# Performance work log

Measured on AMD Instinct MI355X. Metric: run time of the kernel, lower is better.

Reference implementation:

```python
import math
import jax
import jax.numpy as jnp
from jax import lax

D_MODEL = 1024
BATCH = 8
SEQ = 2048
DEPTH = 2

CTX_LEN = 256
GRID_W = 64
EPS = 1e-6
N_MOD = 6
HEAD_DIM = 64
ATTN_WIDTH = D_MODEL // 2
N_HEADS = ATTN_WIDTH // HEAD_DIM
N_KV_HEADS = 2
Q_PER_KV = N_HEADS // N_KV_HEADS
ROPE_THETA = 10000.0
ATTN_BLOCK = 128
SSD_WIDTH = D_MODEL - ATTN_WIDTH
SSD_HEAD_DIM = 64
SSD_HEADS = SSD_WIDTH // SSD_HEAD_DIM
SSD_GROUPS = 2
HEADS_PER_GROUP = SSD_HEADS // SSD_GROUPS
D_STATE = 128
CONV_WIDTH = 5
SSD_CHUNK = 128
D_FF = -(-8 * D_MODEL // (3 * 256)) * 256
Q_DIM = N_HEADS * HEAD_DIM
KV_DIM = N_KV_HEADS * HEAD_DIM
BC_DIM = SSD_GROUPS * D_STATE
XBC_DIM = SSD_WIDTH + 2 * BC_DIM
IN_DIM = Q_DIM + 2 * KV_DIM + SSD_WIDTH + XBC_DIM + SSD_HEADS
IN_SPLITS = (Q_DIM, Q_DIM + KV_DIM, Q_DIM + 2 * KV_DIM, Q_DIM + 2 * KV_DIM + SSD_WIDTH,
             Q_DIM + 2 * KV_DIM + SSD_WIDTH + XBC_DIM)


def rmsnorm(x, w):
    xf = x.astype(jnp.float32)
    y = xf * lax.rsqrt(jnp.mean(xf * xf, axis=-1, keepdims=True) + EPS)
    return (y * w.astype(jnp.float32)).astype(x.dtype)


def axial_rope_tables(rows):
    row = jnp.repeat(jnp.arange(rows, dtype=jnp.float32), GRID_W)
    col = jnp.tile(jnp.arange(GRID_W, dtype=jnp.float32), rows)
    n_freq = HEAD_DIM // 4
    freqs = ROPE_THETA ** (-jnp.arange(n_freq, dtype=jnp.float32) / n_freq)
    ang = jnp.concatenate([row[:, None] * freqs, col[:, None] * freqs], axis=-1)
    return jnp.cos(ang), jnp.sin(ang)


def apply_rope(x, cos, sin):
    half = HEAD_DIM // 2
    x1, x2 = x[..., :half], x[..., half:]
    c = cos[None, :, None, :].astype(x.dtype)
    s = sin[None, :, None, :].astype(x.dtype)
    return jnp.concatenate([x1 * c - x2 * s, x1 * s + x2 * c], axis=-1)


def block_attention(q, k, v):
    b, n = q.shape[:2]
    nb = n // ATTN_BLOCK
    qb = q.reshape(b, nb, ATTN_BLOCK, N_KV_HEADS, Q_PER_KV, HEAD_DIM).transpose(1, 0, 2, 3, 4, 5)
    scale = HEAD_DIM ** -0.5

    def one_block(q_blk):
        s = jnp.einsum('bqkgd,bskd->bkgqs', q_blk, k).astype(jnp.float32) * scale
        p = jax.nn.softmax(s, axis=-1).astype(v.dtype)
        return jnp.einsum('bkgqs,bskd->bqkgd', p, v)

    o = lax.map(one_block, qb)
    return o.transpose(1, 0, 2, 3, 4, 5).reshape(b, n, N_HEADS * HEAD_DIM)


def depthwise_conv_silu(x, w, bias):
    y = lax.conv_general_dilated(
        x, w[:, None, :].astype(x.dtype), window_strides=(1,),
        padding=[(CONV_WIDTH // 2, CONV_WIDTH // 2)],
        dimension_numbers=('NWC', 'WIO', 'NWC'), feature_group_count=x.shape[-1])
    return jax.nn.silu(y + bias.astype(x.dtype))


def ssd_scan(x, dt, A, B, C, h0):
    b, L, H, P = x.shape
    nc = L // SSD_CHUNK
    f32 = jnp.float32
    Bh = jnp.repeat(B.astype(f32), HEADS_PER_GROUP, axis=2).reshape(b, nc, SSD_CHUNK, H, D_STATE)
    Ch = jnp.repeat(C.astype(f32), HEADS_PER_GROUP, axis=2).reshape(b, nc, SSD_CHUNK, H, D_STATE)
    xdt = (x.astype(f32) * dt[..., None]).reshape(b, nc, SSD_CHUNK, H, P)
    acum = jnp.cumsum((dt * A).reshape(b, nc, SSD_CHUNK, H), axis=2)
    lower = jnp.tril(jnp.ones((SSD_CHUNK, SSD_CHUNK), dtype=bool))[None, None, :, :, None]
    seg = acum[:, :, :, None, :] - acum[:, :, None, :, :]
    decay = jnp.exp(jnp.where(lower, seg, -jnp.inf))
    scores = jnp.einsum('bcihn,bcjhn->bcijh', Ch, Bh) * decay
    y_intra = jnp.einsum('bcijh,bcjhp->bcihp', scores, xdt)
    decay_to_end = jnp.exp(acum[:, :, -1:, :] - acum)
    chunk_states = jnp.einsum('bcjhn,bcjh,bcjhp->bchpn', Bh, decay_to_end, xdt)
    chunk_decay = jnp.exp(acum[:, :, -1, :])

    def step(h, inp):
        s_c, d_c = inp
        return h * d_c[:, :, None, None] + s_c, h

    h_final, h_in = lax.scan(step, h0, (chunk_states.transpose(1, 0, 2, 3, 4), chunk_decay.transpose(1, 0, 2)))
    h_in = h_in.transpose(1, 0, 2, 3, 4)
    y_inter = jnp.einsum('bcihn,bcih,bchpn->bcihp', Ch, jnp.exp(acum), h_in)
    return (y_intra + y_inter).reshape(b, L, H, P), h_final


def hybrid_mixer(h_lat, h_ctx, cos, sin, w_in, q_norm, k_norm, conv_w, conv_b, dt_bias_fwd, dt_bias_bwd,
                 a_log_fwd, a_log_bwd, d_skip, ssd_norm, w_out, with_ctx_out):
    b, n_lat, _ = h_lat.shape
    n_ctx = h_ctx.shape[1]
    f32 = jnp.float32
    q_l, k_l, v_l, z_l, xbc_l, dt_l = jnp.split(h_lat @ w_in, IN_SPLITS, axis=-1)
    q_c, k_c, v_c, z_c, xbc_c, dt_c = jnp.split(h_ctx @ w_in, IN_SPLITS, axis=-1)

    def heads(q, k, v, n):
        q = rmsnorm(q.reshape(b, n, N_HEADS, HEAD_DIM), q_norm)
        k = rmsnorm(k.reshape(b, n, N_KV_HEADS, HEAD_DIM), k_norm)
        return q, k, v.reshape(b, n, N_KV_HEADS, HEAD_DIM)

    q_l, k_l, v_l = heads(q_l, k_l, v_l, n_lat)
    q_c, k_c, v_c = heads(q_c, k_c, v_c, n_ctx)
    q_l = apply_rope(q_l, cos, sin)
    k_l = apply_rope(k_l, cos, sin)
    k_all = jnp.concatenate([k_c, k_l], axis=1)
    v_all = jnp.concatenate([v_c, v_l], axis=1)
    attn_l = block_attention(q_l, k_all, v_all)

    def ssd_inputs(xbc, n):
        xbc = depthwise_conv_silu(xbc, conv_w, conv_b)
        xs, Bs, Cs = jnp.split(xbc, (SSD_WIDTH, SSD_WIDTH + BC_DIM), axis=-1)
        return (xs.reshape(b, n, SSD_HEADS, SSD_HEAD_DIM), Bs.reshape(b, n, SSD_GROUPS, D_STATE),
                Cs.reshape(b, n, SSD_GROUPS, D_STATE))

    xs_l, B_l, C_l = ssd_inputs(xbc_l, n_lat)
    xs_c, B_c, C_c = ssd_inputs(xbc_c, n_ctx)
    ys_l, ys_c = [], []
    for dt_bias, a_log, reverse in ((dt_bias_fwd, a_log_fwd, False), (dt_bias_bwd, a_log_bwd, True)):
        A = -jnp.exp(a_log.astype(f32))
        d_l = jax.nn.softplus(dt_l.astype(f32) + dt_bias.astype(f32))
        d_c = jax.nn.softplus(dt_c.astype(f32) + dt_bias.astype(f32))
        flip = (lambda t: jnp.flip(t, axis=1)) if reverse else (lambda t: t)
        h0 = jnp.zeros((b, SSD_HEADS, SSD_HEAD_DIM, D_STATE), f32)
        y_c, h_ctx_final = ssd_scan(flip(xs_c), flip(d_c), A, flip(B_c), flip(C_c), h0)
        y_l, _ = ssd_scan(flip(xs_l), flip(d_l), A, flip(B_l), flip(C_l), h_ctx_final)
        ys_l.append(flip(y_l))
        ys_c.append(flip(y_c))

    def ssd_output(y, xs, z, n):
        y = (y + d_skip.astype(f32)[:, None] * xs.astype(f32)).astype(z.dtype).reshape(b, n, SSD_WIDTH)
        return rmsnorm(y * jax.nn.silu(z), ssd_norm)

    out_l = jnp.concatenate([attn_l, ssd_output(ys_l[0] + ys_l[1], xs_l, z_l, n_lat)], axis=-1) @ w_out
    if not with_ctx_out:
        return out_l, None
    attn_c = block_attention(q_c, k_c, v_c)
    out_c = jnp.concatenate([attn_c, ssd_output(ys_c[0] + ys_c[1], xs_c, z_c, n_ctx)], axis=-1) @ w_out
    return out_l, out_c


def swiglu(h, w_gate, w_up, w_down):
    return (jax.nn.silu(h @ w_gate) * (h @ w_up)) @ w_down


def setup_inputs(seed: int = 0) -> dict:
    key = jax.random.key(seed)
    ks = jax.random.split(key, 24)
    f32 = jnp.float32
    L = DEPTH

    def nrm(k, shape, scale):
        return jax.random.normal(k, shape, f32) * scale

    def gain(k, shape):
        return 1.0 + 0.05 * jax.random.normal(k, shape, f32)

    dt0 = jnp.exp(jax.random.uniform(ks[14], (L, 2, SSD_HEADS), f32, math.log(1e-3), math.log(1e-1)))
    dt_bias = dt0 + jnp.log(-jnp.expm1(-dt0))
    a_log = jnp.log(jax.random.uniform(ks[15], (L, 2, SSD_HEADS), f32, 1.0, 16.0))
    nk = jax.random.split(ks[6], 4)
    return {
        'x': nrm(ks[0], (BATCH, SEQ, D_MODEL), 1.0),
        'c': nrm(ks[1], (BATCH, D_MODEL), 1.0),
        'ctx': nrm(ks[2], (BATCH, CTX_LEN, D_MODEL), 1.0),
        'c_ctx': nrm(ks[3], (D_MODEL,), 1.0),
        'w_mod': nrm(ks[4], (L, D_MODEL, N_MOD * D_MODEL), 0.5 * D_MODEL ** -0.5),
        'b_mod': nrm(ks[5], (L, N_MOD * D_MODEL), 0.02),
        'norm_mix_pre': gain(nk[0], (L, D_MODEL)),
        'norm_mix_post': gain(nk[1], (L, D_MODEL)),
        'norm_ffn_pre': gain(nk[2], (L, D_MODEL)),
        'norm_ffn_post': gain(nk[3], (L, D_MODEL)),
        'w_in': nrm(ks[10], (L, D_MODEL, IN_DIM), D_MODEL ** -0.5),
        'q_norm': gain(ks[11], (L, HEAD_DIM)),
        'k_norm': gain(ks[12], (L, HEAD_DIM)),
        'conv_w': nrm(ks[13], (L, CONV_WIDTH, XBC_DIM), CONV_WIDTH ** -0.5),
        'conv_b': nrm(ks[16], (L, XBC_DIM), 0.02),
        'dt_bias_fwd': dt_bias[:, 0],
        'dt_bias_bwd': dt_bias[:, 1],
        'a_log_fwd': a_log[:, 0],
        'a_log_bwd': a_log[:, 1],
        'd_skip': 1.0 + 0.1 * jax.random.normal(ks[17], (L, SSD_HEADS), f32),
        'ssd_norm': gain(ks[18], (L, SSD_WIDTH)),
        'w_out': nrm(ks[19], (L, D_MODEL, D_MODEL), D_MODEL ** -0.5),
        'w_gate': nrm(ks[20], (L, D_MODEL, D_FF), D_MODEL ** -0.5),
        'w_up': nrm(ks[21], (L, D_MODEL, D_FF), D_MODEL ** -0.5),
        'w_down': nrm(ks[22], (L, D_FF, D_MODEL), D_FF ** -0.5),
    }


def reference(x, c, ctx, c_ctx, w_mod, b_mod, norm_mix_pre, norm_mix_post, norm_ffn_pre, norm_ffn_post,
              w_in, q_norm, k_norm, conv_w, conv_b, dt_bias_fwd, dt_bias_bwd, a_log_fwd, a_log_bwd, d_skip,
              ssd_norm, w_out, w_gate, w_up, w_down):
    n_lat = x.shape[1]
    rows = n_lat // GRID_W
    cos, sin = axial_rope_tables(rows)
# ... rest of the reference not shown
```

## Files before the change

### kernel.hip

```cpp
#include <hip/hip_runtime.h>
#include <hip/hip_cooperative_groups.h>
#include <hip/hip_bf16.h>
#include <cstdio>
#include <cstdint>
#include <cmath>
namespace cg = cooperative_groups;
#ifndef PHM
#define PHM 0xffff
#endif
#ifndef REPM
#define REPM 0
#endif
namespace pg8 {
#define PG8_LAS __attribute__((address_space(3)))
typedef unsigned short bf16_t;
typedef short bf16x8 __attribute__((ext_vector_type(8)));
typedef float f32x4 __attribute__((ext_vector_type(4)));
typedef unsigned u32x4 __attribute__((ext_vector_type(4)));
constexpr int BM = 256, BK = 64, HALF = 128, HTB = HALF * BK * 2  , STAGE_BYTES = 8 * HTB, NXCD = 8, WGM = 8;

__host__ __device__ __forceinline__ int lds_byte(int r, int c) { const int st = (r >> 4) * 2 + (c >> 5), rr = r & 15, cc = c & 31, ob = rr * 64 + cc * 2; return st * 1024 + (ob ^ (((ob >> 9) & 1) << 5)); }
__host__ __device__ __forceinline__ void stage_rc(int b, int& R, int& C) { const int st = b / 1024, sb = b % 1024, swz = sb ^ (((sb >> 9) & 1) << 5); R = (st >> 1) * 16 + swz / 64; C = (st & 1) * 32 + (swz % 64) / 2; }
__host__ __device__ __forceinline__ int perm32(int rho) { const int n = rho >> 4, i = rho & 15; return 8 * (i >> 2) + 4 * n + (i & 3); }

// ... 443 lines not shown
constexpr int DMODEL = 1024, NBATCH = 8, SEQ = 2048, CTXL = 256, DEPTH = 2;
constexpr int NLAT = NBATCH * SEQ, NCTX = NBATCH * CTXL, MALL = NLAT + NCTX;
constexpr int DFF = 2816, INDIM = 2312, NIN = 2304, P2W = 1792, KVLEN = CTXL + SEQ;
constexpr int NCHUNK = MALL / 128;
constexpr float EPS = 1e-6f;
constexpr float QSCALE = 0.125f * 1.4426950408889634f;
constexpr size_t al256(size_t x) { return (x + 255) & ~(size_t)255; }
constexpr size_t O_CTL = 0, CTL_BYTES = 32768, CTL_PANEL = 16384;
constexpr size_t O_MOD = CTL_BYTES;
constexpr size_t O_DTRAW = O_MOD + al256((size_t)DEPTH * 9 * 6144 * 4);
constexpr size_t O_DTF = O_DTRAW + al256((size_t)MALL * 8 * 4);
constexpr size_t O_DTB = O_DTF + al256((size_t)MALL * 8 * 4);
constexpr size_t O_CD = O_DTB + al256((size_t)MALL * 8 * 4);
constexpr size_t O_W = O_CD + al256((size_t)2 * NCHUNK * 8 * 4);
constexpr size_t WL_IN = 0, WL_OUT = WL_IN + (size_t)NIN * 1024 * 2, WL_GU = WL_OUT + (size_t)1024 * 1024 * 2, WL_D = WL_GU + (size_t)2 * DFF * 1024 * 2, WL_SIZE = WL_D + (size_t)1024 * DFF * 2;
constexpr size_t O_XC = O_W + DEPTH * WL_SIZE;
constexpr size_t O_H = O_XC + (size_t)NCTX * 1024 * 4;
constexpr size_t O_P2 = O_H + (size_t)MALL * 1024 * 2;
constexpr size_t O_Y = O_P2 + (size_t)MALL * P2W * 2;
constexpr size_t O_KN = O_Y + (size_t)MALL * 1024 * 2;
constexpr size_t O_VN = O_KN + (size_t)NBATCH * KVLEN * 128 * 2;
constexpr size_t O_XT = O_VN + (size_t)NBATCH * KVLEN * 128 * 2;
constexpr size_t O_BT = O_XT + (size_t)512 * MALL * 2;
constexpr size_t O_BM = O_BT + (size_t)256 * MALL * 2;
constexpr size_t O_CM = O_BM + (size_t)MALL * 256 * 2;
constexpr size_t O_END = O_CM + (size_t)MALL * 256 * 2;
constexpr size_t O_XS = O_END;
constexpr size_t O_END2 = O_XS + (size_t)NLAT * 4 * 4;
constexpr size_t O_ACT = O_P2;
static_assert(O_ACT + (size_t)MALL * DFF * 2 <= O_KN, "ACT overlay");
static_assert(O_END2 <= ((size_t)256 << 20), "workspace");
static_assert((size_t)2 * NCHUNK * 8 * 64 * 128 * 2 <= (size_t)MALL * 1024 * 2, "S overlay");
constexpr int LDS_BYTES = 147456, RING_BYTES = 131072;

typedef unsigned short bf16;
typedef unsigned v4u __attribute__((ext_vector_type(4)));
typedef unsigned v2u __attribute__((ext_vector_type(2)));
typedef float f32x4 __attribute__((ext_vector_type(4)));
typedef float f32x16 __attribute__((ext_vector_type(16)));
typedef short bf16x8 __attribute__((ext_vector_type(8)));
typedef short s16x4 __attribute__((ext_vector_type(4)));

__device__ __forceinline__ unsigned f2bf(float f) { unsigned u = __builtin_bit_cast(unsigned, f); return (u + 0x7fffu + ((u >> 16) & 1u)) >> 16; }
typedef float f32x2_k __attribute__((ext_vector_type(2))); typedef __bf16 bf16x2_k __attribute__((ext_vector_type(2)));
__device__ __forceinline__ unsigned pk2(float lo, float hi) { f32x2_k v = {lo, hi}; bf16x2_k b = __builtin_convertvector(v, bf16x2_k); return __builtin_bit_cast(unsigned, b); }
__device__ __forceinline__ float sigm(float z) { return __builtin_amdgcn_rcpf(1.0f + __expf(-z)); }
__device__ __forceinline__ float bflo(unsigned w) { return __builtin_bit_cast(float, w << 16); }
__device__ __forceinline__ float bfhi(unsigned w) { return __builtin_bit_cast(float, w & 0xffff0000u); }
__device__ __forceinline__ float bf1(bf16 v) { return __builtin_bit_cast(float, (unsigned)v << 16); }
__device__ __forceinline__ float wave_sum(float v) {
#pragma unroll
    for (int o = 1; o < 64; o <<= 1) v += __shfl_xor(v, o);
    return v;
}
template <int CTRL, int RM> __device__ __forceinline__ float dpp_addf(float v) { const int o = __builtin_amdgcn_update_dpp(0, __builtin_bit_cast(int, v), CTRL, RM, 0xf, false); return v + __builtin_bit_cast(float, o); }
__device__ __forceinline__ float dpp_sum32_last(float v) { v = dpp_addf<0xb1, 0xf>(v); v = dpp_addf<0x4e, 0xf>(v); v = dpp_addf<0x114, 0xf>(v); v = dpp_addf<0x118, 0xf>(v); v = dpp_addf<0x142, 0xa>(v); return v; }
#ifndef OLDSUM
#define OLDSUM 0
#endif
__device__ __forceinline__ float wave_sum_fast(float v) { if (OLDSUM) return wave_sum(v); v = dpp_sum32_last(v); v = dpp_addf<0x143, 0xc>(v); return __builtin_bit_cast(float, __builtin_amdgcn_readlane(__builtin_bit_cast(int, v), 63)); }
__device__ __forceinline__ float dpp_sum8_all(float v) { v = dpp_addf<0xb1, 0xf>(v); v = dpp_addf<0x4e, 0xf>(v); v = dpp_addf<0x141, 0xf>(v); return v; }
__device__ __forceinline__ float dpp_sum16_all(float v) { v = dpp_sum8_all(v); v = dpp_addf<0x140, 0xf>(v); return v; }
__device__ __forceinline__ float wave_incl_scan(float v, int lane) {
#pragma unroll
    for (int o = 1; o < 64; o <<= 1) { const float t = __shfl_up(v, o); if (lane >= o) v += t; }
    return v;
}
__device__ __forceinline__ int crow16(int r, int hi) { return (r & 3) + 8 * (r >> 2) + 4 * hi; }
#define MFMA32(a, b, c) __builtin_amdgcn_mfma_f32_32x32x16_bf16((a), (b), (c), 0, 0, 0)

#define LAS __attribute__((address_space(3)))
#define XB_TMO      128
#define XB_XCNT(j)  (256  + 64 * (j))
#define XB_XSUB(j)  (1280 + 64 * (j))
#define XB_XGEN(j)  (2304 + 64 * (j))
#define XB_TOP      3328
#define XB_TOPGEN   3392
#define XCD_BAR_WORDS 3456
#define XB_SPIN_CAP (1u << 18)

__device__ __forceinline__ unsigned xb_ld(unsigned* p)              { return __hip_atomic_load(p, __ATOMIC_RELAXED, __HIP_MEMORY_SCOPE_AGENT); }
__device__ __forceinline__ unsigned xb_add(unsigned* p, unsigned v) { return __hip_atomic_fetch_add(p, v, __ATOMIC_RELAXED, __HIP_MEMORY_SCOPE_AGENT); }
__device__ __forceinline__ unsigned xb_xcc_id() { return (unsigned)__builtin_amdgcn_s_getreg((3 << 11) | 20) & 0xFu; }
#define XB_SPIN(cond, bar) do { unsigned _sp = 0; while (cond) { __builtin_amdgcn_s_sleep(1); \
    if ((++_sp & 255u) == 0u) { if (xb_ld(&(bar)[XB_TMO])) break; if (_sp > XB_SPIN_CAP) { atomicAdd(&(bar)[XB_TMO], 1u); break; } } } } while (0)

struct XcdBarrier {
    unsigned* bar; unsigned x;
    volatile LAS unsigned* st;
};

__device__ __forceinline__ XcdBarrier xcd_barrier_post(unsigned* bar, volatile LAS unsigned* st) {
    XcdBarrier b; b.bar = bar; b.x = xb_xcc_id(); b.st = st;
    if (threadIdx.x == 0) (void)xb_add(&bar[XB_XCNT(b.x)], 1u);
    return b;
}
__device__ __forceinline__ void xcd_barrier_complete(unsigned* bar, unsigned x, unsigned& nloc, unsigned& nx) {
    const unsigned G = gridDim.x * gridDim.y * gridDim.z;
    unsigned sum, cnt, mine, sp = 0u;
    for (;;) {
        sum = 0u; cnt = 0u; mine = 0u;
#pragma unroll
        for (unsigned j = 0; j < 16; ++j) { const unsigned c = xb_ld(&bar[XB_XCNT(j)]); sum += c; cnt += (c > 0u) ? 1u : 0u; mine = (j == x) ? c : mine; }
        if (sum == G) break;
        __builtin_amdgcn_s_sleep(1);
        if ((++sp & 255u) == 0u) { if (xb_ld(&bar[XB_TMO])) break; if (sp > XB_SPIN_CAP) { atomicAdd(&bar[XB_TMO], 1u); break; } }
    }
    nloc = mine > 0u ? mine : 1u; nx = cnt > 0u ? cnt : 1u;
}

__device__ __forceinline__ void xcd_barrier(const XcdBarrier& b) {
    asm volatile("s_waitcnt vmcnt(0)" ::: "memory");
    __syncthreads();
    if (threadIdx.x == 0) {
        unsigned* bar = b.bar;
        __builtin_amdgcn_s_waitcnt(0);
        unsigned nloc = b.st[0], nx = b.st[1];
        if (nloc == 0u) { xcd_barrier_complete(bar, b.x, nloc, nx); b.st[0] = nloc; b.st[1] = nx; }
        const unsigned old = xb_add(&bar[XB_XSUB(b.x)], 1u);
        const unsigned gen = old / nloc;
        if (old + 1u == (gen + 1u) * nloc) {
            __builtin_amdgcn_fence(__ATOMIC_RELEASE, "agent");
            asm volatile("s_waitcnt vmcnt(0)" ::: "memory");
            const unsigned og = xb_add(&bar[XB_TOP], 1u);
            const unsigned tg = og / nx;
            if (og + 1u == (tg + 1u) * nx) xb_add(&bar[XB_TOPGEN], 1u);
            else XB_SPIN(xb_ld(&bar[XB_TOPGEN]) == tg, bar);
            __builtin_amdgcn_fence(__ATOMIC_ACQUIRE, "agent");
            xb_add(&bar[XB_XGEN(b.x)], 1u);
            asm volatile("s_waitcnt vmcnt(0)" ::: "memory");
        } else {
            XB_SPIN(xb_ld(&bar[XB_XGEN(b.x)]) == gen, bar);
            __builtin_amdgcn_fence(__ATOMIC_ACQUIRE, "agent");
            asm volatile("s_waitcnt vmcnt(0)" ::: "memory");
        }
    }
    __syncthreads();
}

struct Args { const float* in[25]; float* out; unsigned char* ws; };
typedef const __attribute__((address_space(4))) Args* kargp_t;
struct Frame {
    unsigned char* lds; int tid, lane, wave, G, bid;
    kargp_t ap; float* out; unsigned char* ws;
    __device__ __forceinline__ const float* inp(int i) const { kargp_t p = ap; asm volatile("" : "+s"(p)); return (const float*)(const __attribute__((address_space(1))) float*)p->in[i]; }
    __device__ __forceinline__ void fresh() { int t = threadIdx.x; asm volatile("" : "+v"(t)); tid = t; lane = t & 63; wave = __builtin_amdgcn_readfirstlane(t >> 6); }
    __device__ __forceinline__ unsigned char* wsp() const { __attribute__((address_space(1))) unsigned char* p = (__attribute__((address_space(1))) unsigned char*)ws; asm volatile("" : "+s"(p)); return (unsigned char*)p; }
    __device__ __forceinline__ float* outp() const { __attribute__((address_space(1))) float* p = (__attribute__((address_space(1))) float*)out; asm volatile("" : "+s"(p)); return (float*)p; }
};
__device__ __forceinline__ int gu_row(int a) { return 256 * (a >> 7) + (a & 127); }
__device__ __forceinline__ void transpose_item(const float* W, int ldw, int K, int N, bf16* WT, int mode, float* scr, int item, int lane) {
    const int nblk = N / 32, kb = item / nblk, nb = item % nblk, k0 = 64 * kb, n0 = 32 * nb;
#pragma unroll 8
    for (int i = 0; i < 32; ++i) { const int kk = 2 * i + (lane >> 5); scr[kk * 33 + (lane & 31)] = __builtin_nontemporal_load(W + (size_t)(k0 + kk) * ldw + n0 + (lane & 31)); }
    __builtin_amdgcn_s_waitcnt(0xc07f); asm volatile("s_waitcnt lgkmcnt(0)" ::: "memory");
    const int c = lane & 7;
#pragma unroll
    for (int j = 0; j < 4; ++j) { const int n = (lane >> 3) + 8 * j; const float* s = scr + (8 * c) * 33 + n;
        v4u o; o.x = pk2(s[0 * 33], s[1 * 33]); o.y = pk2(s[2 * 33], s[3 * 33]); o.z = pk2(s[4 * 33], s[5 * 33]); o.w = pk2(s[6 * 33], s[7 * 33]);
        const int a = n0 + n; const int drow = mode == 0 ? a : gu_row(a) + (mode == 2 ? 128 : 0);
        *(v4u*)(WT + (size_t)drow * K + k0 + 8 * c) = o; }
    asm volatile("s_waitcnt lgkmcnt(0)" ::: "memory");
}
__device__ __forceinline__ void phase_prologue(Frame& F) {
    F.fresh();
    __syncthreads();
    float* ldsf = (float*)F.lds;
// ... 406 lines not shown
            __builtin_amdgcn_sched_barrier(0);
#pragma unroll
            for (int s = 0; s < 2; ++s) {
                v4u pa; pa.x = pk2(gt[8 * s], gt[8 * s + 1]); pa.y = pk2(gt[8 * s + 2], gt[8 * s + 3]); pa.z = pk2(gt[8 * s + 4], gt[8 * s + 5]); pa.w = pk2(gt[8 * s + 6], gt[8 * s + 7]);
                const bf16x8 afr = __builtin_bit_cast(bf16x8, pa);
#pragma unroll
                for (int pt = 0; pt < 2; ++pt) { const bf16* xp = XT + (size_t)(h * 64 + 32 * pt + r32) * MALL + rb + 32 * jt + 16 * s + 4 * hi;
                    const v2u lo = *(const v2u*)xp, hi4 = *(const v2u*)(xp + 8); v4u bb; bb.x = lo.x; bb.y = lo.y; bb.z = hi4.x; bb.w = hi4.y;
                    ya[pt] = MFMA32(afr, __builtin_bit_cast(bf16x8, bb), ya[pt]); }
            }
            __builtin_amdgcn_sched_barrier(0);
        }
        float rs[16];
#pragma unroll
        for (int r = 0; r < 16; ++r) rs[r] = 0.f;
#pragma unroll
        for (int pt = 0; pt < 2; ++pt) {
            const int ch = h * 64 + 32 * pt + r32;
#pragma unroll
            for (int q = 0; q < 4; ++q) { const v2u xv = *(const v2u*)(XT + (size_t)ch * MALL + rb + 32 * ib + 8 * q + 4 * hi);
                const float xs[4] = {bflo(xv.x), bfhi(xv.x), bflo(xv.y), bfhi(xv.y)};
#pragma unroll
                for (int e = 0; e < 4; ++e) { const int r = 4 * q + e; const float z = bf1(P2[(rb + 32 * ib + crow16(r, hi)) * P2W + 256 + ch]);
                    const float yv = (ya[pt][r] + dsk * xs[e]) * (z * sigm(z)); ya[pt][r] = yv; rs[r] += yv * yv; } }
            __builtin_amdgcn_sched_barrier(0);
        }
#pragma unroll
        for (int r = 0; r < 16; ++r) { float v = rs[r]; v += __shfl_xor(v, 1); v += __shfl_xor(v, 2); v += __shfl_xor(v, 4); v += __shfl_xor(v, 8); v += __shfl_xor(v, 16); rs[r] = v; }
        float* sq = ssqb + (ib & 1) * 256;
        if (r32 == 0) {
#pragma unroll
            for (int r = 0; r < 16; ++r) sq[h * 32 + crow16(r, hi)] = rs[r];
        }
        __syncthreads();
#pragma unroll
        for (int r = 0; r < 16; ++r) { const int il = crow16(r, hi); float tot = 0.f;
#pragma unroll
            for (int w = 0; w < 8; ++w) tot += sq[w * 32 + il];
            const float rstd = 1.0f / sqrtf(tot * (1.0f / 512.0f) + EPS);
            bf16* yo = Y + (rb + 32 * ib + il) * 1024 + 512 + h * 64 + r32;
            yo[0] = (bf16)f2bf(ya[0][r] * rstd * nw0); yo[32] = (bf16)f2bf(ya[1][r] * rstd * nw1); }
    }
    __syncthreads();
}
template <int NIB> __device__ __forceinline__ void ssd3_unit2(Frame& F, int l, int c, int i0) {
    F.fresh();
    const int lane = F.lane, tid = F.tid, h = F.wave, g = h >> 2, r32 = lane & 31, hi = lane >> 5;
    constexpr int PB = 264;
    bf16* Bs = (bf16*)F.lds; bf16* Cs = Bs + 128 * PB;
    float* tab = (float*)(F.lds + (128 + 64) * PB * 2) + h * 768;
    float* ssqb = (float*)(F.lds + (128 + 64) * PB * 2) + 8 * 768;
    const bf16* XT = (const bf16*)(F.wsp() + O_XT); const bf16* BMp = (const bf16*)(F.wsp() + O_BM); const bf16* CMp = (const bf16*)(F.wsp() + O_CM);
    const bf16* P2 = (const bf16*)(F.wsp() + O_P2); bf16* Y = (bf16*)(F.wsp() + O_Y);
    const float* DTF = (const float*)(F.wsp() + O_DTF); const float* DTB = (const float*)(F.wsp() + O_DTB);
    const bf16* S = (const bf16*)(F.wsp() + O_H);
    const size_t rb = (size_t)c * 128;
    {
        v4u tb[8], tc[2 * NIB];
#pragma unroll
        for (int q = 0; q < 8; ++q) { const int idx = tid + 512 * q; tb[q] = *(const v4u*)(BMp + (rb + (idx >> 5)) * 256 + (idx & 31) * 8); }
#pragma unroll
        for (int q = 0; q < 2 * NIB; ++q) { const int idx = tid + 512 * q; tc[q] = *(const v4u*)(CMp + (rb + i0 + (idx >> 5)) * 256 + (idx & 31) * 8); }
        const float Af = -expf(F.inp(17)[l * 8 + h]), Ab = -expf(F.inp(18)[l * 8 + h]);
        { const float d0 = DTF[(rb + 2 * lane) * 8 + h], d1 = DTF[(rb + 2 * lane + 1) * 8 + h]; const float a0 = d0 * Af, a1 = d1 * Af;
          const float inc = wave_incl_scan(a0 + a1, lane);
          tab[2 * lane] = inc - a1; tab[2 * lane + 1] = inc; tab[256 + 2 * lane] = d0; tab[256 + 2 * lane + 1] = d1;
          const float cend = __shfl(inc, 16 * (lane >> 4) + 15);
          tab[512 + 2 * lane] = __expf(cend - (inc - a1)) * d0; tab[512 + 2 * lane + 1] = __expf(cend - inc) * d1; }
        { const float d0 = DTB[(rb + 2 * lane) * 8 + h], d1 = DTB[(rb + 2 * lane + 1) * 8 + h]; const float a0 = d0 * Ab, a1 = d1 * Ab;
          const float inc = wave_incl_scan(a0 + a1, lane); const float tot = __shfl(inc, 63);
          tab[128 + 2 * lane] = tot - (inc - a0 - a1); tab[128 + 2 * lane + 1] = tot - (inc - a1); tab[384 + 2 * lane] = d0; tab[384 + 2 * lane + 1] = d1;
          const float estart = __shfl(inc - a0 - a1, 16 * (lane >> 4));
          tab[640 + 2 * lane] = __expf((inc - a0 - a1) - estart) * d0; tab[640 + 2 * lane + 1] = __expf((inc - a1) - estart) * d1; }
#pragma unroll
        for (int q = 0; q < 8; ++q) { const int idx = tid + 512 * q; *(v4u*)(Bs + (idx >> 5) * PB + (idx & 31) * 8) = tb[q]; }
#pragma unroll
        for (int q = 0; q < 2 * NIB; ++q) { const int idx = tid + 512 * q; *(v4u*)(Cs + (idx >> 5) * PB + (idx & 31) * 8) = tc[q]; }
    }
    __syncthreads();
    const float* cumf = tab; const float* rcum = tab + 128; const float* dtf = tab + 256; const float* dtb = tab + 384; const float* wjf = tab + 512; const float* wjb = tab + 640;
    const bf16* Hf = S + ((size_t)(0 * NCHUNK + c) * 8 + h) * 8192; const bf16* Hb = S + ((size_t)(1 * NCHUNK + c) * 8 + h) * 8192;
    const bf16* cbase = Cs + r32 * PB + g * 128 + 8 * hi;
    const bf16* bbase = Bs + r32 * PB + g * 128 + 8 * hi;
    const float dsk = F.inp(19)[l * 8 + h];
    f32x16 ya[NIB][2];
#pragma unroll
    for (int a = 0; a < NIB; ++a)
#pragma unroll
        for (int b = 0; b < 2; ++b)
#pragma unroll
            for (int r = 0; r < 16; ++r) ya[a][b][r] = 0.f;
#define SSD3_HLOAD(dst, Hp, pt_) do { _Pragma("unroll") for (int ks = 0; ks < 8; ++ks) dst[ks] = *(const bf16x8*)((Hp) + (size_t)(32 * (pt_) + r32) * 128 + 16 * ks + 8 * hi); } while (0)
#define SSD3_INTER(hq_, pt_, et_) do { _Pragma("unroll") for (int ib2 = 0; ib2 < NIB; ++ib2) { f32x16 t; _Pragma("unroll") for (int r = 0; r < 16; ++r) t[r] = 0.f; \
        _Pragma("unroll") for (int ks = 0; ks < 8; ++ks) t = MFMA32(hq_[ks], *(const bf16x8*)(cbase + 32 * ib2 * PB + 16 * ks), t); \
        const float ei_ = __expf((et_)[i0 + 32 * ib2 + r32]); \
        _Pragma("unroll") for (int r = 0; r < 16; ++r) ya[ib2][pt_][r] += t[r] * ei_; } } while (0)
    {
        bf16x8 hq0[8], hq1[8];
        SSD3_HLOAD(hq0, Hf, 0);
#pragma unroll 1
        for (int dir = 0; dir < 2; ++dir) {
            const bf16* Hc = dir ? Hb : Hf; const float* et = dir ? rcum : cumf;
            SSD3_HLOAD(hq1, Hc, 1);
            SSD3_INTER(hq0, 0, et);
            SSD3_HLOAD(hq0, Hb, 0);
            SSD3_INTER(hq1, 1, et);
        }
    }
#define SSD3_ZLOAD(dst, ib2_) do { _Pragma("unroll") for (int pt = 0; pt < 2; ++pt) _Pragma("unroll") for (int q = 0; q < 4; ++q) dst[pt][q] = __builtin_nontemporal_load((const v2u*)(P2 + (rb + i0 + 32 * (ib2_) + r32) * P2W + 256 + h * 64 + 32 * pt + 8 * q + 4 * hi)); } while (0)
    v2u zv0[2][4], zv1[2][4];
#define SSD3_XLOAD(dst, jt_) do { _Pragma("unroll") for (int s2 = 0; s2 < 2; ++s2) _Pragma("unroll") for (int pt = 0; pt < 2; ++pt) { \
        const bf16* xp = XT + (size_t)(h * 64 + 32 * pt + r32) * MALL + rb + 32 * (jt_) + 16 * s2 + 4 * hi; dst[s2][pt][0] = *(const v2u*)xp; dst[s2][pt][1] = *(const v2u*)(xp + 8); } } while (0)
#define SSD3_INTRA(xq_, jt_) do { _Pragma("unroll") for (int ib2 = 0; ib2 < NIB; ++ib2) { const int ib = (i0 >> 5) + ib2; f32x16 gt; _Pragma("unroll") for (int r = 0; r < 16; ++r) gt[r] = 0.f; \
        _Pragma("unroll") for (int ks = 0; ks < 8; ++ks) gt = MFMA32(*(const bf16x8*)(bbase + 32 * (jt_) * PB + 16 * ks), *(const bf16x8*)(cbase + 32 * ib2 * PB + 16 * ks), gt); \
        const float cif = cumf[32 * ib + r32], cib = rcum[32 * ib + r32]; \
        if ((jt_) < ib) { const float rf = __expf(cif - cumf[32 * (jt_) + 31]); _Pragma("unroll") for (int r = 0; r < 16; ++r) gt[r] *= rf * wjf[32 * (jt_) + crow16(r, hi)]; } \
        else if ((jt_) > ib) { const float rf = __expf(cib - rcum[32 * (jt_)]); _Pragma("unroll") for (int r = 0; r < 16; ++r) gt[r] *= rf * wjb[32 * (jt_) + crow16(r, hi)]; } \
        else { _Pragma("unroll") for (int r = 0; r < 16; ++r) { const int jl = crow16(r, hi), j = 32 * (jt_) + jl; \
            const float fwd = jl <= r32 ? __expf(cif - cumf[j]) * dtf[j] : 0.f, bwd = jl >= r32 ? __expf(cib - rcum[j]) * dtb[j] : 0.f; gt[r] = gt[r] * (fwd + bwd) + (jl == r32 ? dsk : 0.f); } } \
        _Pragma("unroll") for (int s2 = 0; s2 < 2; ++s2) { \
            v4u pa; pa.x = pk2(gt[8 * s2], gt[8 * s2 + 1]); pa.y = pk2(gt[8 * s2 + 2], gt[8 * s2 + 3]); pa.z = pk2(gt[8 * s2 + 4], gt[8 * s2 + 5]); pa.w = pk2(gt[8 * s2 + 6], gt[8 * s2 + 7]); \
            const bf16x8 afr = __builtin_bit_cast(bf16x8, pa); \
            _Pragma("unroll") for (int pt = 0; pt < 2; ++pt) { v4u bb; bb.x = xq_[s2][pt][0].x; bb.y = xq_[s2][pt][0].y; bb.z = xq_[s2][pt][1].x; bb.w = xq_[s2][pt][1].y; \
                ya[ib2][pt] = MFMA32(__builtin_bit_cast(bf16x8, bb), afr, ya[ib2][pt]); } } \
        __builtin_amdgcn_sched_barrier(0); } } while (0)
    {
        v2u xq0[2][2][2], xq1[2][2][2];
        SSD3_XLOAD(xq0, 0);
#pragma unroll 1
        for (int jp = 0; jp < 2; ++jp) {
            SSD3_XLOAD(xq1, 2 * jp + 1);
            SSD3_INTRA(xq0, 2 * jp);
            SSD3_XLOAD(xq0, (2 * jp + 2) & 3);
            SSD3_INTRA(xq1, 2 * jp + 1);
        }
    }
#undef SSD3_HLOAD
#undef SSD3_INTER
#undef SSD3_XLOAD
#undef SSD3_INTRA
#define SSD3_EPI(ib2, zv_) do { float rsum = 0.f; \
        _Pragma("unroll") for (int pt = 0; pt < 2; ++pt) _Pragma("unroll") for (int q = 0; q < 4; ++q) { const v2u zz = zv_[pt][q]; const float zf[4] = {bflo(zz.x), bfhi(zz.x), bflo(zz.y), bfhi(zz.y)}; \
            _Pragma("unroll") for (int e = 0; e < 4; ++e) { const int r = 4 * q + e; const float yv = ya[ib2][pt][r] * (zf[e] * sigm(zf[e])); ya[ib2][pt][r] = yv; rsum += yv * yv; } } \
        rsum += __shfl_xor(rsum, 32); \
        float* sq = ssqb + (ib2) * 256; \
        if (hi == 0) sq[h * 32 + r32] = rsum; \
        __syncthreads(); \
        float tot = 0.f; _Pragma("unroll") for (int w = 0; w < 8; ++w) tot += sq[w * 32 + r32]; \
        const float rstd = 1.0f / sqrtf(tot * (1.0f / 512.0f) + EPS); \
        bf16* yo = Y + (rb + i0 + 32 * (ib2) + r32) * 1024 + 512 + h * 64 + 4 * hi; const float* nwp = F.inp(20) + l * 512 + h * 64 + 4 * hi; \
        _Pragma("unroll") for (int pt = 0; pt < 2; ++pt) _Pragma("unroll") for (int q = 0; q < 4; ++q) { const f32x4 nw = *(const f32x4*)(nwp + 32 * pt + 8 * q); \
            v2u o; o.x = pk2(ya[ib2][pt][4 * q] * rstd * nw.x, ya[ib2][pt][4 * q + 1] * rstd * nw.y); o.y = pk2(ya[ib2][pt][4 * q + 2] * rstd * nw.z, ya[ib2][pt][4 * q + 3] * rstd * nw.w); \
            *(v2u*)(yo + 32 * pt + 8 * q) = o; } \
        __builtin_amdgcn_sched_barrier(0); } while (0)
    SSD3_ZLOAD(zv0, 0);
    SSD3_EPI(0, zv0);
    if constexpr (NIB == 2) { SSD3_ZLOAD(zv1, 1); SSD3_EPI(1, zv1); }
#undef SSD3_EPI
#undef SSD3_ZLOAD
    __syncthreads();
}
__device__ __forceinline__ void phase_mix(Frame& F, int l) {
    using abf = attn_body::bf16;
    const abf* Yq = (const abf*)(F.wsp() + O_Y); const abf* KN = (const abf*)(F.wsp() + O_KN); const abf* VN = (const abf*)(F.wsp() + O_VN);
    for (int rp_ = 0; rp_ < ((REPM & 64) ? 2 : 1); ++rp_) {
        for (int u = F.bid; u < 256; u += F.G) ssd3_unit2<2>(F, l, u >> 1, (u & 1) * 64);
        if (l == 0) for (int q = (F.bid + F.G - 64 % F.G) % F.G; q < 64; q += F.G) ssd3_unit2<1>(F, l, 128 + (q >> 2), (q & 3) * 32);
    }
    __syncthreads();
    if (REPM & 1024) for (int u = F.bid; u < 512; u += F.G) {
        const int b = u >> 6, hq = (u >> 3) & 7, qb = u & 7; const size_t qrow = (size_t)b * SEQ + qb * 256;
        attn_body::attn_unit<8, P2W>(Yq + qrow * 1024 + hq * 64, KN + (size_t)b * KVLEN * 128 + (hq >> 2) * 64, VN + (size_t)b * KVLEN * 128 + (hq >> 2) * 64, (abf*)(F.wsp() + O_P2) + qrow * P2W + 768 + hq * 64, KVLEN / 64, (char*)F.lds);
    }
    const int vcu = (F.G % 8 == 0) ? (F.bid & 7) * (F.G >> 3) + (F.bid >> 3) : F.bid;
    for (int u = vcu; u < 512; u += F.G) {
        const int b = u >> 6, hq = (u >> 3) & 7, qb = u & 7; const size_t qrow = (size_t)b * SEQ + qb * 256;
        attn_body::attn_unit<8>(Yq + qrow * 1024 + hq * 64, KN + (size_t)b * KVLEN * 128 + (hq >> 2) * 64, VN + (size_t)b * KVLEN * 128 + (hq >> 2) * 64, (abf*)Yq + qrow * 1024 + hq * 64, KVLEN / 64, (char*)F.lds);
    }
    if (l == 0) {
        for (int u = F.bid; u < 64; u += F.G) {
            const int b = u >> 3, hq = u & 7; const size_t qrow = (size_t)NLAT + b * CTXL;
            attn_body::attn_unit<8>(Yq + qrow * 1024 + hq * 64, KN + (size_t)b * KVLEN * 128 + (hq >> 2) * 64, VN + (size_t)b * KVLEN * 128 + (hq >> 2) * 64, (abf*)Yq + qrow * 1024 + hq * 64, CTXL / 64, (char*)F.lds);
        }
    }
}
template <int GC> __global__ void __launch_bounds__(NWAVES * 64, 2) hybrid_fwd(Args args) {
    extern __shared__ __attribute__((aligned(16))) unsigned char lds[];
    cg::grid_group grid = cg::this_grid();
    volatile LAS unsigned* bst = (volatile LAS unsigned*)((LAS unsigned char*)lds + RING_BYTES + 320);
    if (threadIdx.x < 2) bst[threadIdx.x] = 0u;
    __syncthreads();
    (void)xcd_barrier_post((unsigned*)args.ws, bst);
    Frame F;
    F.lds = lds; F.tid = threadIdx.x; F.lane = F.tid & 63; F.wave = __builtin_amdgcn_readfirstlane(F.tid >> 6); F.G = GC ? GC : (int)gridDim.x; F.bid = blockIdx.x;
    F.ap = (kargp_t)__builtin_amdgcn_kernarg_segment_ptr();
    F.out = args.out; F.ws = args.ws;
    PG8_LAS unsigned char* ldsg = (PG8_LAS unsigned char*)lds;
    pg8::bf16_t* Hb = (pg8::bf16_t*)(F.wsp() + O_H);

#define GSYNC() do { XcdBarrier b_; b_.bar = (unsigned*)F.wsp(); b_.x = xb_xcc_id(); b_.st = bst; xcd_barrier(b_); if (REPM & 1) xcd_barrier(b_); } while (0)
    for (int rp_ = 0; rp_ < ((REPM & 128) ? 2 : 1); ++rp_) if (PHM & 1) phase_prologue(F);
    if (args.ws == nullptr) grid.sync();
    GSYNC();
    for (int rp_ = 0; rp_ < ((REPM & 512) ? 2 : 1); ++rp_) if (PHM & 2) phase_rows<false, true, true>(F, 0, MALL, 0, F.G, true, 0, 0, 0, 0, 0, 6);
    GSYNC();
#ifndef LUNROLL
#define LUNROLL 2
#endif
#pragma unroll LUNROLL
    for (int l = 0; l < DEPTH; ++l) {
        const pg8::bf16_t* wl = (const pg8::bf16_t*)(F.wsp() + O_W + (size_t)l * WL_SIZE);
        const int mrows = l == 0 ? MALL : NLAT;
        for (int rp_ = 0; rp_ < ((REPM & 2) ? 2 : 1); ++rp_) if (PHM & 4) {
            pg8::Gemm g{Hb, wl + WL_IN / 2, MALL, NIN, 1024}; pg8::StaticOrder S; S.init(MALL, NIN, F.G, F.bid);
            pg8::EpiStoreBf16 E{(pg8::bf16_t*)(F.wsp() + O_Y), 1024, (pg8::bf16_t*)(F.wsp() + O_P2), P2W, 2};
            pg8::gemm_phase<pg8::EpiStoreBf16, pg8::StaticOrder, PG8_ALIGN, PG8_SP2>(ldsg, g, S, E);
        }
        GSYNC();
        if (PHM & 8) phase_post(F, l);
        GSYNC();
#ifndef SSD12
#define SSD12 0
#endif
        if (SSD12) { for (int rp_ = 0; rp_ < ((REPM & 32) ? 2 : 1); ++rp_) phase_ssd12(F, l); }
        else { phase_ssd1(F, l); GSYNC(); phase_ssd2(F); }
        GSYNC();
        if (PHM & 64) phase_mix(F, l);
        GSYNC();
        const int nparts = l == 0 ? 2 : 1;
        for (int part = 0; part < nparts; ++part) {
            const bool cx = part == 1; const size_t roff = cx ? (size_t)NLAT * 1024 : 0;
            if (!cx || F.bid < 32) {
                pg8::Gemm g{(const pg8::bf16_t*)(F.wsp() + O_Y) + roff, wl + WL_OUT / 2, cx ? NCTX : NLAT, 1024, 1024}; pg8::StaticOrder S; S.init(cx ? NCTX : NLAT, 1024, cx ? 32 : F.G, F.bid);
                pg8::EpiStoreBf16 E{Hb + roff, 1024, Hb + roff, 1024, 1 << 20};
                pg8::gemm_phase<pg8::EpiStoreBf16, pg8::StaticOrder, PG8_ALIGN, PG8_SP2>(ldsg, g, S, E);
            }
// ... 56 lines not shown
```

Before: 1.502 ms.

## Transpose SSD output accumulator layout and move D-skip into epilogue; lengthen barrier spin sleep

Swaps the MFMA operand order in the SSD inter- and intra-chunk products so the output accumulator is held transposed: rows are spread across registers and channels across lanes. The D-skip term is taken out of the diagonal intra-chunk block and applied in the epilogue by reloading x from the transposed buffer. The epilogue now does its row sum-of-squares with DPP/shuffle reductions, gathers z and writes Y as scalar per-element loads and stores instead of vector accesses, and computes exp per register rather than once per lane. Separately, the cross-XCD barrier spin sleeps longer per iteration, which cuts polling traffic but may add wake-up latency.

```diff
diff --git a/kernel.hip b/kernel.hip
--- a/kernel.hip
+++ b/kernel.hip
@@ -549,7 +549,7 @@
 __device__ __forceinline__ unsigned xb_ld(unsigned* p)              { return __hip_atomic_load(p, __ATOMIC_RELAXED, __HIP_MEMORY_SCOPE_AGENT); }
 __device__ __forceinline__ unsigned xb_add(unsigned* p, unsigned v) { return __hip_atomic_fetch_add(p, v, __ATOMIC_RELAXED, __HIP_MEMORY_SCOPE_AGENT); }
 __device__ __forceinline__ unsigned xb_xcc_id() { return (unsigned)__builtin_amdgcn_s_getreg((3 << 11) | 20) & 0xFu; }
-#define XB_SPIN(cond, bar) do { unsigned _sp = 0; while (cond) { __builtin_amdgcn_s_sleep(1); \
+#define XB_SPIN(cond, bar) do { unsigned _sp = 0; while (cond) { __builtin_amdgcn_s_sleep(4); \
     if ((++_sp & 255u) == 0u) { if (xb_ld(&(bar)[XB_TMO])) break; if (_sp > XB_SPIN_CAP) { atomicAdd(&(bar)[XB_TMO], 1u); break; } } } } while (0)
 
 struct XcdBarrier {
@@ -1122,7 +1122,6 @@
     const bf16* Hf = S + ((size_t)(0 * NCHUNK + c) * 8 + h) * 8192; const bf16* Hb = S + ((size_t)(1 * NCHUNK + c) * 8 + h) * 8192;
     const bf16* cbase = Cs + r32 * PB + g * 128 + 8 * hi;
     const bf16* bbase = Bs + r32 * PB + g * 128 + 8 * hi;
-    const float dsk = F.inp(19)[l * 8 + h];
     f32x16 ya[NIB][2];
 #pragma unroll
     for (int a = 0; a < NIB; ++a)
@@ -1132,9 +1131,8 @@
             for (int r = 0; r < 16; ++r) ya[a][b][r] = 0.f;
 #define SSD3_HLOAD(dst, Hp, pt_) do { _Pragma("unroll") for (int ks = 0; ks < 8; ++ks) dst[ks] = *(const bf16x8*)((Hp) + (size_t)(32 * (pt_) + r32) * 128 + 16 * ks + 8 * hi); } while (0)
 #define SSD3_INTER(hq_, pt_, et_) do { _Pragma("unroll") for (int ib2 = 0; ib2 < NIB; ++ib2) { f32x16 t; _Pragma("unroll") for (int r = 0; r < 16; ++r) t[r] = 0.f; \
-        _Pragma("unroll") for (int ks = 0; ks < 8; ++ks) t = MFMA32(hq_[ks], *(const bf16x8*)(cbase + 32 * ib2 * PB + 16 * ks), t); \
-        const float ei_ = __expf((et_)[i0 + 32 * ib2 + r32]); \
-        _Pragma("unroll") for (int r = 0; r < 16; ++r) ya[ib2][pt_][r] += t[r] * ei_; } } while (0)
+        _Pragma("unroll") for (int ks = 0; ks < 8; ++ks) t = MFMA32(*(const bf16x8*)(cbase + 32 * ib2 * PB + 16 * ks), hq_[ks], t); \
+        _Pragma("unroll") for (int r = 0; r < 16; ++r) ya[ib2][pt_][r] += t[r] * __expf((et_)[i0 + 32 * ib2 + crow16(r, hi)]); } } while (0)
     {
         bf16x8 hq0[8], hq1[8];
         SSD3_HLOAD(hq0, Hf, 0);
@@ -1147,8 +1145,8 @@
             SSD3_INTER(hq1, 1, et);
         }
     }
-#define SSD3_ZLOAD(dst, ib2_) do { _Pragma("unroll") for (int pt = 0; pt < 2; ++pt) _Pragma("unroll") for (int q = 0; q < 4; ++q) dst[pt][q] = __builtin_nontemporal_load((const v2u*)(P2 + (rb + i0 + 32 * (ib2_) + r32) * P2W + 256 + h * 64 + 32 * pt + 8 * q + 4 * hi)); } while (0)
-    v2u zv0[2][4], zv1[2][4];
+#define SSD3_ZLOAD(dst, ib2_) do { _Pragma("unroll") for (int pt = 0; pt < 2; ++pt) _Pragma("unroll") for (int r = 0; r < 16; ++r) dst[pt][r] = __builtin_nontemporal_load(P2 + (rb + i0 + 32 * (ib2_) + crow16(r, hi)) * P2W + 256 + h * 64 + 32 * pt + r32); } while (0)
+    unsigned short zv0[2][16], zv1[2][16];
 #define SSD3_XLOAD(dst, jt_) do { _Pragma("unroll") for (int s2 = 0; s2 < 2; ++s2) _Pragma("unroll") for (int pt = 0; pt < 2; ++pt) { \
         const bf16* xp = XT + (size_t)(h * 64 + 32 * pt + r32) * MALL + rb + 32 * (jt_) + 16 * s2 + 4 * hi; dst[s2][pt][0] = *(const v2u*)xp; dst[s2][pt][1] = *(const v2u*)(xp + 8); } } while (0)
 #define SSD3_INTRA(xq_, jt_) do { _Pragma("unroll") for (int ib2 = 0; ib2 < NIB; ++ib2) { const int ib = (i0 >> 5) + ib2; f32x16 gt; _Pragma("unroll") for (int r = 0; r < 16; ++r) gt[r] = 0.f; \
@@ -1157,12 +1155,12 @@
         if ((jt_) < ib) { const float rf = __expf(cif - cumf[32 * (jt_) + 31]); _Pragma("unroll") for (int r = 0; r < 16; ++r) gt[r] *= rf * wjf[32 * (jt_) + crow16(r, hi)]; } \
         else if ((jt_) > ib) { const float rf = __expf(cib - rcum[32 * (jt_)]); _Pragma("unroll") for (int r = 0; r < 16; ++r) gt[r] *= rf * wjb[32 * (jt_) + crow16(r, hi)]; } \
         else { _Pragma("unroll") for (int r = 0; r < 16; ++r) { const int jl = crow16(r, hi), j = 32 * (jt_) + jl; \
-            const float fwd = jl <= r32 ? __expf(cif - cumf[j]) * dtf[j] : 0.f, bwd = jl >= r32 ? __expf(cib - rcum[j]) * dtb[j] : 0.f; gt[r] = gt[r] * (fwd + bwd) + (jl == r32 ? dsk : 0.f); } } \
+            const float fwd = jl <= r32 ? __expf(cif - cumf[j]) * dtf[j] : 0.f, bwd = jl >= r32 ? __expf(cib - rcum[j]) * dtb[j] : 0.f; gt[r] *= (fwd + bwd); } } \
         _Pragma("unroll") for (int s2 = 0; s2 < 2; ++s2) { \
             v4u pa; pa.x = pk2(gt[8 * s2], gt[8 * s2 + 1]); pa.y = pk2(gt[8 * s2 + 2], gt[8 * s2 + 3]); pa.z = pk2(gt[8 * s2 + 4], gt[8 * s2 + 5]); pa.w = pk2(gt[8 * s2 + 6], gt[8 * s2 + 7]); \
             const bf16x8 afr = __builtin_bit_cast(bf16x8, pa); \
             _Pragma("unroll") for (int pt = 0; pt < 2; ++pt) { v4u bb; bb.x = xq_[s2][pt][0].x; bb.y = xq_[s2][pt][0].y; bb.z = xq_[s2][pt][1].x; bb.w = xq_[s2][pt][1].y; \
-                ya[ib2][pt] = MFMA32(__builtin_bit_cast(bf16x8, bb), afr, ya[ib2][pt]); } } \
+                ya[ib2][pt] = MFMA32(afr, __builtin_bit_cast(bf16x8, bb), ya[ib2][pt]); } } \
         __builtin_amdgcn_sched_barrier(0); } } while (0)
     {
         v2u xq0[2][2][2], xq1[2][2][2];
@@ -1179,19 +1177,23 @@
 #undef SSD3_INTER
 #undef SSD3_XLOAD
 #undef SSD3_INTRA
-#define SSD3_EPI(ib2, zv_) do { float rsum = 0.f; \
-        _Pragma("unroll") for (int pt = 0; pt < 2; ++pt) _Pragma("unroll") for (int q = 0; q < 4; ++q) { const v2u zz = zv_[pt][q]; const float zf[4] = {bflo(zz.x), bfhi(zz.x), bflo(zz.y), bfhi(zz.y)}; \
-            _Pragma("unroll") for (int e = 0; e < 4; ++e) { const int r = 4 * q + e; const float yv = ya[ib2][pt][r] * (zf[e] * sigm(zf[e])); ya[ib2][pt][r] = yv; rsum += yv * yv; } } \
-        rsum += __shfl_xor(rsum, 32); \
+    const float dsk = F.inp(19)[l * 8 + h];
+    const float nw0 = F.inp(20)[l * 512 + h * 64 + r32], nw1 = F.inp(20)[l * 512 + h * 64 + 32 + r32];
+#define SSD3_EPI(ib2, zv_) do { float rs[16]; _Pragma("unroll") for (int r = 0; r < 16; ++r) rs[r] = 0.f; \
+        _Pragma("unroll") for (int pt = 0; pt < 2; ++pt) { const int ch = h * 64 + 32 * pt + r32; \
+            _Pragma("unroll") for (int q = 0; q < 4; ++q) { const v2u xv = *(const v2u*)(XT + (size_t)ch * MALL + rb + i0 + 32 * (ib2) + 8 * q + 4 * hi); \
+                const float xs[4] = {bflo(xv.x), bfhi(xv.x), bflo(xv.y), bfhi(xv.y)}; \
+                _Pragma("unroll") for (int e = 0; e < 4; ++e) { const int r = 4 * q + e; const float z = bf1(zv_[pt][r]); \
+                    const float yv = (ya[ib2][pt][r] + dsk * xs[e]) * (z * sigm(z)); ya[ib2][pt][r] = yv; rs[r] += yv * yv; } } } \
+        _Pragma("unroll") for (int r = 0; r < 16; ++r) { float v = dpp_sum16_all(rs[r]); v += __shfl_xor(v, 16); rs[r] = v; } \
         float* sq = ssqb + (ib2) * 256; \
-        if (hi == 0) sq[h * 32 + r32] = rsum; \
+        if (r32 == 0) { _Pragma("unroll") for (int r = 0; r < 16; ++r) sq[h * 32 + crow16(r, hi)] = rs[r]; } \
         __syncthreads(); \
-        float tot = 0.f; _Pragma("unroll") for (int w = 0; w < 8; ++w) tot += sq[w * 32 + r32]; \
-        const float rstd = 1.0f / sqrtf(tot * (1.0f / 512.0f) + EPS); \
-        bf16* yo = Y + (rb + i0 + 32 * (ib2) + r32) * 1024 + 512 + h * 64 + 4 * hi; const float* nwp = F.inp(20) + l * 512 + h * 64 + 4 * hi; \
-        _Pragma("unroll") for (int pt = 0; pt < 2; ++pt) _Pragma("unroll") for (int q = 0; q < 4; ++q) { const f32x4 nw = *(const f32x4*)(nwp + 32 * pt + 8 * q); \
-            v2u o; o.x = pk2(ya[ib2][pt][4 * q] * rstd * nw.x, ya[ib2][pt][4 * q + 1] * rstd * nw.y); o.y = pk2(ya[ib2][pt][4 * q + 2] * rstd * nw.z, ya[ib2][pt][4 * q + 3] * rstd * nw.w); \
-            *(v2u*)(yo + 32 * pt + 8 * q) = o; } \
+        _Pragma("unroll") for (int r = 0; r < 16; ++r) { const int il = crow16(r, hi); float tot = 0.f; \
+            _Pragma("unroll") for (int w = 0; w < 8; ++w) tot += sq[w * 32 + il]; \
+            const float rstd = 1.0f / sqrtf(tot * (1.0f / 512.0f) + EPS); \
+            bf16* yo = Y + (rb + i0 + 32 * (ib2) + il) * 1024 + 512 + h * 64 + r32; \
+            yo[0] = (bf16)f2bf(ya[ib2][0][r] * rstd * nw0); yo[32] = (bf16)f2bf(ya[ib2][1][r] * rstd * nw1); } \
         __builtin_amdgcn_sched_barrier(0); } while (0)
     SSD3_ZLOAD(zv0, 0);
     SSD3_EPI(0, zv0);
```

Result: no change. 1.491 ms (-0.7%).
